# Performance work log

Hardware: AMD Instinct MI355X
Metric: run time of the kernel (lower is better)

Reference implementation:

```python
"""Hybrid decoder trunk: DEPTH layers, each a macaron pair of half-step SwiGLU FFNs around a
parallel two-branch token mixer (causal multi-scale pooling + chunked causal spatial gating),
with sandwich RMSNorm around every sub-layer.

Inputs : x (BATCH, SEQ, D_MODEL) float32 plus per-layer parameters stacked on a leading DEPTH axis.
Output : (BATCH, SEQ, D_MODEL).
"""
import jax, jax.numpy as jnp
from jax import lax

D_MODEL = 2048
BATCH = 4
SEQ = 4096
DEPTH = 4

D_FF = 5632
POOL_WINDOWS = (2, 4, 8, 16)
N_POOL_GROUPS = len(POOL_WINDOWS)
POOL_WIDTH = 1024
POOL_GROUP_DIM = POOL_WIDTH // N_POOL_GROUPS
SGU_HEADS = 8
SGU_HEAD_DIM = 128
SGU_WIDTH = SGU_HEADS * SGU_HEAD_DIM
CHUNK = 128
IN_PROJ_WIDTH = POOL_WIDTH + 2 * SGU_WIDTH + 2 * D_MODEL
MACARON_WEIGHT = 0.5
EPS = 1e-6


def rmsnorm(x, g):
    xf = x.astype(jnp.float32)
    var = jnp.mean(xf * xf, axis=-1, keepdims=True)
    return (xf * lax.rsqrt(var + EPS)).astype(x.dtype) * g


def swiglu(h, w_up, w_down):
    gate, up = jnp.split(h @ w_up, 2, axis=-1)
    return (jax.nn.silu(gate) * up) @ w_down


def pool_mixer(p, w_group, scale):
    """Causal multi-scale average pooling minus identity, per-group linear map, per-channel scale.
    p: (B, S, POOL_WIDTH); w_group: (G, C, C); scale: (POOL_WIDTH,)."""
    B, S, _ = p.shape
    maxw = POOL_WINDOWS[-1]
    pf = p.astype(jnp.float32)
    cs = jnp.cumsum(pf, axis=1)
    cs_pad = jnp.pad(cs, ((0, 0), (maxw, 0), (0, 0)))
    pos = jnp.arange(1, S + 1, dtype=jnp.int32)
    outs = []
    for g, w in enumerate(POOL_WINDOWS):
        sl = slice(g * POOL_GROUP_DIM, (g + 1) * POOL_GROUP_DIM)
        prev = cs_pad[:, maxw - w: maxw - w + S, sl]
        cnt = jnp.minimum(pos, w).astype(jnp.float32)[None, :, None]
        outs.append((cs[:, :, sl] - prev) / cnt - pf[:, :, sl])
    d = jnp.stack(outs, axis=2).astype(p.dtype)
    y = jnp.einsum('bsgc,gcd->bsgd', d, w_group)
    return y.reshape(B, S, POOL_WIDTH) * scale


def spatial_gating(u, v, v_gain, w_s, b_s):
    """Chunked causal spatial gating unit: u * (tril(W_s) v + b) within 128-position chunks.
    u, v: (B, S, SGU_WIDTH); w_s: (H, CHUNK, CHUNK); b_s: (H, CHUNK)."""
    B, S, _ = u.shape
    n_chunks = S // CHUNK
    v = rmsnorm(v, v_gain)
    vc = v.reshape(B, n_chunks, CHUNK, SGU_HEADS, SGU_HEAD_DIM)
    w = w_s * jnp.tril(jnp.ones((CHUNK, CHUNK), dtype=w_s.dtype))
    s = jnp.einsum('hts,bnshc->bnthc', w, vc) + b_s.T[None, None, :, :, None]
    return u * s.reshape(B, S, SGU_WIDTH)


def setup_inputs(seed: int = 0) -> dict:
    key = jax.random.key(seed)
    ks = jax.random.split(key, 32)
    L, D = DEPTH, D_MODEL

    def dense(k, shape, fan_in):
        return jax.random.normal(k, shape, jnp.float32) * (fan_in ** -0.5)

    def gain(k, shape):
        return 1.0 + 0.05 * jax.random.normal(k, shape, jnp.float32)

    return {
        "x": jax.random.normal(ks[0], (BATCH, SEQ, D), jnp.float32),
        "g_ffn1_pre": gain(ks[1], (L, D)),
        "w_ffn1_up": dense(ks[2], (L, D, 2 * D_FF), D),
        "w_ffn1_down": dense(ks[3], (L, D_FF, D), D_FF),
        "g_ffn1_post": gain(ks[4], (L, D)),
        "g_mix_pre": gain(ks[5], (L, D)),
        "w_in": dense(ks[6], (L, D, IN_PROJ_WIDTH), D),
        "pool_group_w": dense(ks[7], (L, N_POOL_GROUPS, POOL_GROUP_DIM, POOL_GROUP_DIM), POOL_GROUP_DIM),
        "pool_scale": gain(ks[8], (L, POOL_WIDTH)),
        "w_pool_out": dense(ks[9], (L, POOL_WIDTH, D), POOL_WIDTH),
        "sgu_v_gain": gain(ks[10], (L, SGU_WIDTH)),
        "sgu_w_s": dense(ks[11], (L, SGU_HEADS, CHUNK, CHUNK), CHUNK),
        "sgu_b_s": gain(ks[12], (L, SGU_HEADS, CHUNK)),
        "w_sgu_out": dense(ks[13], (L, SGU_WIDTH, D), SGU_WIDTH),
        "w_out": dense(ks[14], (L, D, D), D),
        "g_mix_post": gain(ks[15], (L, D)),
        "g_ffn2_pre": gain(ks[16], (L, D)),
        "w_ffn2_up": dense(ks[17], (L, D, 2 * D_FF), D),
        "w_ffn2_down": dense(ks[18], (L, D_FF, D), D_FF),
        "g_ffn2_post": gain(ks[19], (L, D)),
    }


def reference(x, g_ffn1_pre, w_ffn1_up, w_ffn1_down, g_ffn1_post, g_mix_pre, w_in,
              pool_group_w, pool_scale, w_pool_out, sgu_v_gain, sgu_w_s, sgu_b_s,
              w_sgu_out, w_out, g_mix_post, g_ffn2_pre, w_ffn2_up, w_ffn2_down, g_ffn2_post):
    splits = (POOL_WIDTH, POOL_WIDTH + SGU_WIDTH, POOL_WIDTH + 2 * SGU_WIDTH,
              POOL_WIDTH + 2 * SGU_WIDTH + D_MODEL)
    for i in range(DEPTH):
        f = swiglu(rmsnorm(x, g_ffn1_pre[i]), w_ffn1_up[i], w_ffn1_down[i])
        x = x + MACARON_WEIGHT * rmsnorm(f, g_ffn1_post[i])

        h = rmsnorm(x, g_mix_pre[i])
        p, u, v, ga, gb = jnp.split(h @ w_in[i], splits, axis=-1)
        y_a = pool_mixer(p, pool_group_w[i], pool_scale[i]) @ w_pool_out[i]
        y_b = spatial_gating(jax.nn.gelu(u), jax.nn.gelu(v), sgu_v_gain[i],
                             sgu_w_s[i], sgu_b_s[i]) @ w_sgu_out[i]
        m = jax.nn.sigmoid(ga) * y_a + jax.nn.sigmoid(gb) * y_b
        x = x + rmsnorm(m @ w_out[i], g_mix_post[i])

        f = swiglu(rmsnorm(x, g_ffn2_pre[i]), w_ffn2_up[i], w_ffn2_down[i])
        x = x + MACARON_WEIGHT * rmsnorm(f, g_ffn2_post[i])
    return x
```

## Files before the change

### kernel.hip

```cpp
#include <hip/hip_runtime.h>
#include <cstdio>
#include <cstdint>

#ifndef MK_ONE_LAUNCH
#define MK_ONE_LAUNCH 1
#endif

namespace pg8 {
#define PG8_LAS __attribute__((address_space(3)))
typedef unsigned short bf16_t;
typedef short bf16x8 __attribute__((ext_vector_type(8)));
typedef float f32x4 __attribute__((ext_vector_type(4)));
typedef float f32x2 __attribute__((ext_vector_type(2)));
typedef unsigned u32x4 __attribute__((ext_vector_type(4)));
typedef unsigned u32x2 __attribute__((ext_vector_type(2)));
constexpr int BM = 256, BK = 64, HALF = 128, HTB = HALF * BK * 2  , STAGE_BYTES = 8 * HTB, NXCD = 8, WGM = 8;

__host__ __device__ __forceinline__ int lds_byte(int r, int c) { const int st = (r >> 4) * 2 + (c >> 5), rr = r & 15, cc = c & 31, ob = rr * 64 + cc * 2; return st * 1024 + (ob ^ (((ob >> 9) & 1) << 5)); }
__host__ __device__ __forceinline__ void stage_rc(int b, int& R, int& C) { const int st = b / 1024, sb = b % 1024, swz = sb ^ (((sb >> 9) & 1) << 5); R = (st >> 1) * 16 + swz / 64; C = (st & 1) * 32 + (swz % 64) / 2; }
__host__ __device__ __forceinline__ int perm32(int rho) { const int n = rho >> 4, i = rho & 15; return 8 * (i >> 2) + 4 * n + (i & 3); }

struct Unit { int pm, pn; };
struct Gemm { const bf16_t* A; const bf16_t* Bt; int M, N, K, lda, ldb, a_pn_koff; };

// ... 103 lines not shown
        const int row0 = u.pm * BM + wr * 64 + fr, col0 = u.pn * BM + wc * 32 + 8 * fq;
#pragma unroll
        for (int ai = 0; ai < 2; ++ai)
#pragma unroll
            for (int m = 0; m < 4; ++m) { const size_t off = (size_t)(row0 + ai * HALF + m * 16) * 2048 + col0;
#pragma unroll
                for (int bj = 0; bj < 2; ++bj) { const u32x4 b = *(const u32x4*)(SGB + off + bj * HALF);
                    const f32x4 s0 = {fmaxf(bf_lo(b[0]), 1e-30f), fmaxf(bf_hi(b[0]), 1e-30f), fmaxf(bf_lo(b[1]), 1e-30f), fmaxf(bf_hi(b[1]), 1e-30f)};
                    const f32x4 s1 = {fmaxf(bf_lo(b[2]), 1e-30f), fmaxf(bf_hi(b[2]), 1e-30f), fmaxf(bf_lo(b[3]), 1e-30f), fmaxf(bf_hi(b[3]), 1e-30f)};
                    *(u32x4*)(O + off + bj * HALF) = pack8(acc[ai][bj][m][0] * s0, acc[ai][bj][m][1] * s1); } }
    }
};

template <class Epi, class Sched, bool ALIGN_EPI = false, bool SP2 = false>
__device__ __forceinline__ void gemm_phase(PG8_LAS unsigned char* lds, const Gemm g, const Sched& S, const Epi& E) {
    int tid = threadIdx.x; asm volatile("" : "+v"(tid));
    const int wid = __builtin_amdgcn_readfirstlane(tid >> 6), lane = tid & 63, wr = wid >> 2, wc = wid & 3, fr = lane & 15, fq = lane >> 4;
    const int K = g.K, nt = K / BK;
    unsigned voffA[2], voffB[2];
#pragma unroll
    for (int i = 0; i < 2; ++i) { int R, C; stage_rc(tid * 16 + i * 8192, R, C); const int Rb = Epi::PERM ? ((R & ~31) + perm32(R & 31)) : R;
        voffA[i] = (unsigned)(R * g.lda + C) * 2u; voffB[i] = (unsigned)(Rb * g.ldb + C) * 2u; }
    const size_t kstep = (size_t)(BK * 2);
    const size_t hstepA = (size_t)HALF * g.lda * 2, hstepB = (size_t)HALF * g.ldb * 2;
    const size_t tstepA = 2 * hstepA, tstepB = 2 * hstepB;
    const unsigned ldsw = (unsigned)wid * 1024u;
    const int aoff = lds_byte(wr * 64 + fr, fq * 8), boff = lds_byte(wc * 32 + fr, fq * 8);
#define PG8_SA(b, h) (((b) * 2 + (h)) * HTB)
#define PG8_SB(b, h) ((4 + (b) * 2 + (h)) * HTB)
#define PG8_STAGE(bufoff, gbase, voff) do { _Pragma("unroll") for (int _i = 0; _i < 2; ++_i) \
        __builtin_amdgcn_global_load_lds((const unsigned*)((const char*)(gbase) + (voff)[_i]), (PG8_LAS unsigned*)(lds + (bufoff) + ldsw + _i * 8192), 16, 0, 0); } while (0)
#define PG8_LDA(dst, b, h) do { _Pragma("unroll") for (int m = 0; m < 4; ++m) _Pragma("unroll") for (int k = 0; k < 2; ++k) dst[m][k] = *(const PG8_LAS bf16x8*)(lds + PG8_SA(b, h) + aoff + m * 2048 + k * 1024); } while (0)
#define PG8_LDB(dst, b, h) do { _Pragma("unroll") for (int n = 0; n < 2; ++n) _Pragma("unroll") for (int k = 0; k < 2; ++k) dst[n][k] = *(const PG8_LAS bf16x8*)(lds + PG8_SB(b, h) + boff + n * 2048 + k * 1024); } while (0)
#define PG8_MMA(ai, bj, At, Bt) do { __builtin_amdgcn_s_setprio(1); _Pragma("unroll") for (int m = 0; m < 4; ++m) _Pragma("unroll") for (int n = 0; n < 2; ++n) _Pragma("unroll") for (int k = 0; k < 2; ++k) \
        acc[ai][bj][m][n] = __builtin_amdgcn_mfma_f32_16x16x32_bf16(Bt[n][k], At[m][k], acc[ai][bj][m][n], 0, 0, 0); __builtin_amdgcn_s_setprio(0); } while (0)
#define PG8_WAIT_V(n) asm volatile("s_waitcnt vmcnt(" #n ")" ::: "memory")
#define PG8_WAIT_L(n) asm volatile("s_waitcnt lgkmcnt(" #n ")" ::: "memory")
#define PG8_BAR __builtin_amdgcn_s_barrier()
#define PG8_SCHED __builtin_amdgcn_sched_barrier(0)
#define PG8_UNIT_PTRS(u, pa, pb) do { const char* _a = (const char*)g.A + (size_t)(u).pm * tstepA + (size_t)(u).pn * (size_t)g.a_pn_koff * 2; const char* _b = (const char*)g.Bt + (size_t)(u).pn * tstepB; \
        if (Epi::SWAP && E.swapped(u)) { pa = _b; pb = _a; } else { pa = _a; pb = _b; } } while (0)
    Unit cur, nxt; int ui = 0;
    if (!S.next(0, cur)) return;
    f32x4 acc[2][2][4][2];
#pragma unroll
    for (int a = 0; a < 2; ++a)
#pragma unroll
        for (int b = 0; b < 2; ++b)
#pragma unroll
            for (int m = 0; m < 4; ++m)
#pragma unroll
                for (int n = 0; n < 2; ++n) acc[a][b][m][n] = (f32x4){0.f, 0.f, 0.f, 0.f};
    bf16x8 At[4][2], B0[2][2], B1[2][2];
    const char* cA; const char* cB; PG8_UNIT_PTRS(cur, cA, cB);
    S.a_ready(cur);
    if constexpr (SP2) {
        PG8_STAGE(PG8_SB(0, 0), cB, voffB); PG8_STAGE(PG8_SB(0, 1), cB + hstepB, voffB); PG8_STAGE(PG8_SA(0, 0), cA, voffA); PG8_STAGE(PG8_SA(0, 1), cA + hstepA, voffA);
        if (wr == 1) PG8_BAR;
        PG8_WAIT_V(2); PG8_BAR;
        PG8_STAGE(PG8_SB(1, 0), cB + kstep, voffB); PG8_STAGE(PG8_SA(1, 0), cA + kstep, voffA); PG8_STAGE(PG8_SB(1, 1), cB + hstepB + kstep, voffB);
        PG8_WAIT_V(6); PG8_BAR;
    } else {
        PG8_STAGE(PG8_SB(0, 0), cB, voffB); PG8_STAGE(PG8_SA(0, 0), cA, voffA); PG8_STAGE(PG8_SB(0, 1), cB + hstepB, voffB); PG8_STAGE(PG8_SA(0, 1), cA + hstepA, voffA);
        if (wr == 1) PG8_BAR;
        PG8_WAIT_V(4); PG8_BAR;
        PG8_STAGE(PG8_SB(1, 0), cB + kstep, voffB); PG8_STAGE(PG8_SA(1, 0), cA + kstep, voffA); PG8_STAGE(PG8_SB(1, 1), cB + hstepB + kstep, voffB);
        PG8_WAIT_V(6); PG8_BAR;
    }
    for (;;) {
        const bool has_next = S.next(ui + 1, nxt);
        const char* nA = cA; const char* nB = cB; if (has_next) PG8_UNIT_PTRS(nxt, nA, nB);
        for (int t = 0; t < nt; t += 2) {
            const bool last = (t == nt - 2);
            const char* a1 = cA + (size_t)(t + 1) * kstep;
            const char* a2 = last ? nA : cA + (size_t)(t + 2) * kstep; const char* b2 = last ? nB : cB + (size_t)(t + 2) * kstep;
            const char* a3 = a2 + kstep; const char* b3 = b2 + kstep;
            if (last && has_next) S.a_ready(nxt);
            if constexpr (Epi::MID) { if (t == (nt >> 1)) { int tz = threadIdx.x; asm volatile("" : "+v"(tz)); const int w2 = __builtin_amdgcn_readfirstlane(tz >> 6), l2 = tz & 63; E.mid(acc, cur, w2 >> 2, w2 & 3, l2 & 15, l2 >> 4); } }
            if constexpr (SP2) {
            PG8_LDB(B0, 0, 0); PG8_LDB(B1, 0, 1); PG8_SCHED; PG8_LDA(At, 0, 0); PG8_STAGE(PG8_SA(1, 1), a1 + hstepA, voffA);
            PG8_WAIT_V(8); PG8_WAIT_L(0); PG8_BAR; PG8_MMA(0, 0, At, B0); PG8_MMA(0, 1, At, B1); PG8_BAR; PG8_SCHED;
            PG8_LDA(At, 0, 1); PG8_STAGE(PG8_SB(0, 0), b2, voffB); PG8_STAGE(PG8_SB(0, 1), b2 + hstepB, voffB); PG8_STAGE(PG8_SA(0, 0), a2, voffA);
            PG8_WAIT_V(8); PG8_WAIT_L(0); PG8_BAR; PG8_MMA(1, 0, At, B0); PG8_MMA(1, 1, At, B1); PG8_BAR; PG8_SCHED;
            PG8_LDB(B0, 1, 0); PG8_LDB(B1, 1, 1); PG8_SCHED; PG8_LDA(At, 1, 0); PG8_STAGE(PG8_SA(0, 1), a2 + hstepA, voffA);
            PG8_WAIT_V(8); PG8_WAIT_L(0); PG8_BAR; PG8_MMA(0, 0, At, B0); PG8_MMA(0, 1, At, B1); PG8_BAR; PG8_SCHED;
            PG8_LDA(At, 1, 1); PG8_STAGE(PG8_SB(1, 0), b3, voffB); PG8_STAGE(PG8_SB(1, 1), b3 + hstepB, voffB); PG8_STAGE(PG8_SA(1, 0), a3, voffA);
            PG8_WAIT_V(8); PG8_WAIT_L(0); PG8_BAR; PG8_MMA(1, 0, At, B0); PG8_MMA(1, 1, At, B1); PG8_BAR; PG8_SCHED;
            } else {
            PG8_LDB(B0, 0, 0); PG8_SCHED; PG8_LDA(At, 0, 0); PG8_STAGE(PG8_SA(1, 1), a1 + hstepA, voffA);
            PG8_WAIT_L(8); PG8_BAR; PG8_WAIT_L(0); PG8_MMA(0, 0, At, B0); PG8_BAR; PG8_SCHED;
            PG8_LDB(B1, 0, 1); PG8_STAGE(PG8_SB(0, 0), b2, voffB);
            PG8_BAR; PG8_WAIT_L(0); PG8_MMA(0, 1, At, B1); PG8_BAR;
            PG8_LDA(At, 0, 1); PG8_STAGE(PG8_SA(0, 0), a2, voffA);
            PG8_BAR; PG8_WAIT_L(0); PG8_MMA(1, 0, At, B0); PG8_BAR; PG8_SCHED;
            PG8_STAGE(PG8_SB(0, 1), b2 + hstepB, voffB);
            PG8_WAIT_V(6); PG8_BAR; PG8_MMA(1, 1, At, B1); PG8_BAR;
            PG8_LDB(B0, 1, 0); PG8_SCHED; PG8_LDA(At, 1, 0); PG8_STAGE(PG8_SA(0, 1), a2 + hstepA, voffA);
            PG8_WAIT_L(8); PG8_BAR; PG8_WAIT_L(0); PG8_MMA(0, 0, At, B0); PG8_BAR; PG8_SCHED;
            PG8_LDB(B1, 1, 1); PG8_STAGE(PG8_SB(1, 0), b3, voffB);
            PG8_BAR; PG8_WAIT_L(0); PG8_MMA(0, 1, At, B1); PG8_BAR;
            PG8_LDA(At, 1, 1); PG8_STAGE(PG8_SA(1, 0), a3, voffA);
            PG8_BAR; PG8_WAIT_L(0); PG8_MMA(1, 0, At, B0); PG8_BAR; PG8_SCHED;
            PG8_STAGE(PG8_SB(1, 1), b3 + hstepB, voffB);
            PG8_WAIT_V(6); PG8_BAR; PG8_MMA(1, 1, At, B1); PG8_BAR;
            }
        }
        if constexpr (ALIGN_EPI) { if (wr == 0) PG8_BAR; }
        { int tz = threadIdx.x; asm volatile("" : "+v"(tz)); const int w2 = __builtin_amdgcn_readfirstlane(tz >> 6), l2 = tz & 63; E(acc, cur, w2 >> 2, w2 & 3, l2 & 15, l2 >> 4); }
        S.done(cur);
        if (!has_next) break;
#pragma unroll
        for (int a = 0; a < 2; ++a)
#pragma unroll
            for (int b = 0; b < 2; ++b)
#pragma unroll
                for (int m = 0; m < 4; ++m)
#pragma unroll
                    for (int n = 0; n < 2; ++n) acc[a][b][m][n] = (f32x4){0.f, 0.f, 0.f, 0.f};
        cur = nxt; cA = nA; cB = nB; ++ui;
        if constexpr (ALIGN_EPI) { if (wr == 1) PG8_BAR; }
    }
    PG8_WAIT_V(0);
    if constexpr (!ALIGN_EPI) { if (wr == 0) PG8_BAR; }
    PG8_BAR;
#undef PG8_SA
#undef PG8_SB
#undef PG8_STAGE
#undef PG8_LDA
#undef PG8_LDB
#undef PG8_MMA
#undef PG8_WAIT_V
#undef PG8_WAIT_L
#undef PG8_BAR
#undef PG8_SCHED
#undef PG8_UNIT_PTRS
}
}

constexpr int NWAVES = 8;
constexpr int BATCH = 4, SEQ = 4096, D = 2048, FF = 5632, NUP = 2 * FF, NIN = 7168, PW = 1024, SW = 1024, NL = 4;
constexpr int M = BATCH * SEQ;
constexpr float EPS = 1e-6f;
constexpr int N_PHASES = 2 + 11 * NL;

constexpr size_t MiB = 1u << 20;
constexpr size_t WS_CTL = 0, CTL_ZERO_BYTES = 1 * MiB;
constexpr size_t WS_W = 2 * MiB;
constexpr size_t LW_UP1 = 0, LW_DN1 = 44 * MiB, LW_WIN = 66 * MiB, LW_WG = 94 * MiB, LW_WPS = 94 * MiB + MiB / 2, LW_WO = 102 * MiB + MiB / 2, LW_UP2 = 110 * MiB + MiB / 2, LW_DN2 = 154 * MiB + MiB / 2;
constexpr size_t LW_STRIDE = 176 * MiB + MiB / 2;
static_assert((size_t)NUP * D * 2 == 44 * MiB && (size_t)D * FF * 2 == 22 * MiB && (size_t)NIN * D * 2 == 28 * MiB && (size_t)1024 * 256 * 2 == MiB / 2 && (size_t)D * D * 2 == 8 * MiB, "weight sizes");
constexpr size_t WS_H = WS_W + NL * LW_STRIDE;
constexpr size_t WS_F = WS_H + 64 * MiB;
constexpr size_t WS_R = WS_F + 64 * MiB;
constexpr size_t WS_ACT = WS_R;
constexpr size_t WS_P = WS_R, WS_U = WS_R + 32 * MiB, WS_VT = WS_R + 64 * MiB, WS_DP = WS_R + 96 * MiB, WS_SGA = WS_R + 128 * MiB, WS_SGB = WS_R + 192 * MiB, WS_YZ = WS_R + 256 * MiB, WS_MM = WS_R + 320 * MiB;
constexpr size_t WS_END = WS_R + 384 * MiB;
constexpr size_t WS_TPO = WS_R, WS_TGS = WS_R + 16 * MiB;
static_assert((size_t)M * FF * 2 <= 384 * MiB && WS_H == 708 * MiB, "ws map");
constexpr int CW_BAR = 4096;

constexpr int RING_OFF = 0, RING_BYTES = 131072;
constexpr int LDSCTL_OFF = RING_BYTES, MISC_OFF = LDSCTL_OFF + 320;
constexpr int LDS_BYTES = 147456;
static_assert(MISC_OFF + 128 <= LDS_BYTES, "LDS map");

#define GAS __attribute__((address_space(1)))
#define LAS __attribute__((address_space(3)))
typedef unsigned short bf16;
typedef unsigned v4u __attribute__((ext_vector_type(4)));
typedef unsigned v2u __attribute__((ext_vector_type(2)));
typedef float f32x4 __attribute__((ext_vector_type(4)));
typedef short bf16x8 __attribute__((ext_vector_type(8)));
typedef GAS unsigned gu32;
#define RLX_AGENT __ATOMIC_RELAXED, __HIP_MEMORY_SCOPE_AGENT
#define LDS_WAIT() asm volatile("s_waitcnt lgkmcnt(0)" ::: "memory")
#define VM_WAIT() asm volatile("s_waitcnt vmcnt(0)" ::: "memory")
__device__ __forceinline__ unsigned f2bf(float f) { unsigned u = __builtin_bit_cast(unsigned, f); return (u + 0x7fffu + ((u >> 16) & 1u)) >> 16; }
__device__ __forceinline__ unsigned pk2(float lo, float hi) { return f2bf(lo) | (f2bf(hi) << 16); }
__device__ __forceinline__ float bflo(unsigned w) { return __uint_as_float(w << 16); }
__device__ __forceinline__ float bfhi(unsigned w) { return __uint_as_float(w & 0xffff0000u); }

#define XB_TMO      128
#define XB_XCNT(j)  (256  + 64 * (j))
#define XB_XSUB(j)  (1280 + 64 * (j))
#define XB_XGEN(j)  (2304 + 64 * (j))
#define XB_TOP      3328
#define XB_TOPGEN   3392
#define XCD_BAR_WORDS 3456
#define XB_SPIN_CAP (1u << 18)

__device__ __forceinline__ unsigned xb_ld(unsigned* p)              { return __hip_atomic_load(p, __ATOMIC_RELAXED, __HIP_MEMORY_SCOPE_AGENT); }
__device__ __forceinline__ unsigned xb_add(unsigned* p, unsigned v) { return __hip_atomic_fetch_add(p, v, __ATOMIC_RELAXED, __HIP_MEMORY_SCOPE_AGENT); }
__device__ __forceinline__ unsigned xb_xcc_id() { return (unsigned)__builtin_amdgcn_s_getreg((3 << 11) | 20) & 0xFu; }
#define XB_SPIN(cond, bar) do { unsigned _sp = 0; while (cond) { __builtin_amdgcn_s_sleep(1); \
    if ((++_sp & 255u) == 0u) { if (xb_ld(&(bar)[XB_TMO])) break; if (_sp > XB_SPIN_CAP) { atomicAdd(&(bar)[XB_TMO], 1u); break; } } } } while (0)

struct XcdBarrier {
    unsigned* bar; unsigned x;
    volatile LAS unsigned* st;
};
__device__ __forceinline__ XcdBarrier xcd_barrier_post(unsigned* bar, volatile LAS unsigned* st) {
    XcdBarrier b; b.bar = bar; b.x = xb_xcc_id(); b.st = st;
    if (threadIdx.x == 0) (void)xb_add(&bar[XB_XCNT(b.x)], 1u);
    return b;
}
__device__ __forceinline__ void xcd_barrier_complete(unsigned* bar, unsigned x, unsigned& nloc, unsigned& nx) {
    const unsigned G = gridDim.x * gridDim.y * gridDim.z;
    unsigned sum, cnt, mine, sp = 0u;
    for (;;) {
        sum = 0u; cnt = 0u; mine = 0u;
#pragma unroll
        for (unsigned j = 0; j < 16; ++j) { const unsigned c = xb_ld(&bar[XB_XCNT(j)]); sum += c; cnt += (c > 0u) ? 1u : 0u; mine = (j == x) ? c : mine; }
        if (sum == G) break;
        __builtin_amdgcn_s_sleep(1);
        if ((++sp & 255u) == 0u) { if (xb_ld(&bar[XB_TMO])) break; if (sp > XB_SPIN_CAP) { atomicAdd(&bar[XB_TMO], 1u); break; } }
    }
    nloc = mine > 0u ? mine : 1u; nx = cnt > 0u ? cnt : 1u;
}
__device__ __forceinline__ void xcd_barrier(const XcdBarrier& b) {
    asm volatile("s_waitcnt vmcnt(0)" ::: "memory");
    __syncthreads();
    if (threadIdx.x == 0) {
        unsigned* bar = b.bar;
        __builtin_amdgcn_s_waitcnt(0);
        unsigned nloc = b.st[0], nx = b.st[1];
        if (nloc == 0u) { xcd_barrier_complete(bar, b.x, nloc, nx); b.st[0] = nloc; b.st[1] = nx; }
        const unsigned old = xb_add(&bar[XB_XSUB(b.x)], 1u);
        const unsigned gen = old / nloc;
        if (old + 1u == (gen + 1u) * nloc) {
            __builtin_amdgcn_fence(__ATOMIC_RELEASE, "agent");
            asm volatile("s_waitcnt vmcnt(0)" ::: "memory");
            const unsigned og = xb_add(&bar[XB_TOP], 1u);
            const unsigned tg = og / nx;
            if (og + 1u == (tg + 1u) * nx) xb_add(&bar[XB_TOPGEN], 1u);
            else XB_SPIN(xb_ld(&bar[XB_TOPGEN]) == tg, bar);
            __builtin_amdgcn_fence(__ATOMIC_ACQUIRE, "agent");
            xb_add(&bar[XB_XGEN(b.x)], 1u);
            asm volatile("s_waitcnt vmcnt(0)" ::: "memory");
        } else {
            XB_SPIN(xb_ld(&bar[XB_XGEN(b.x)]) == gen, bar);
            __builtin_amdgcn_fence(__ATOMIC_ACQUIRE, "agent");
            asm volatile("s_waitcnt vmcnt(0)" ::: "memory");
        }
    }
    __syncthreads();
}

struct Frame {
    LAS unsigned char* lds;
    volatile LAS unsigned* MISC;
    gu32* ctl;
    int vcu, G;
};
struct Lane { int tid, lane, wave; };
__device__ __forceinline__ Lane opaque_lane() { int t = threadIdx.x; asm volatile("" : "+v"(t)); Lane q; q.tid = t; q.lane = t & 63; q.wave = __builtin_amdgcn_readfirstlane(t >> 6); return q; }
__device__ __forceinline__ float wave_sum(float v) {
#pragma unroll
    for (int o = 1; o < 64; o <<= 1) v += __shfl_xor(v, o);
    return v;
}

__device__ __forceinline__ void p0_transpose_item(const float* W, int Ns, bf16* WT, int dld, int koff, int mode, LAS float* scr, int item, int lane) {
    const int nblk = Ns / 32, kb = item / nblk, nb = item % nblk, k0 = 64 * kb, n0 = 32 * nb;
    const int n0s = mode ? (((n0 >> 7) & 1) * FF + (n0 >> 8) * 128 + (n0 & 127)) : n0;
#pragma unroll 8
    for (int i = 0; i < 32; ++i) { const int kk = 2 * i + (lane >> 5); scr[kk * 33 + (lane & 31)] = W[(size_t)(k0 + kk) * Ns + n0s + (lane & 31)]; }
    LDS_WAIT(); asm volatile("" ::: "memory");
    const int c = lane & 7;
#pragma unroll
    for (int j = 0; j < 4; ++j) { const int n = (lane >> 3) + 8 * j; const LAS float* s = scr + (8 * c) * 33 + n;
        v4u o; o.x = pk2(s[0 * 33], s[1 * 33]); o.y = pk2(s[2 * 33], s[3 * 33]); o.z = pk2(s[4 * 33], s[5 * 33]); o.w = pk2(s[6 * 33], s[7 * 33]);
        *(v4u*)(WT + (size_t)(n0 + n) * dld + koff + k0 + 8 * c) = o; }
    LDS_WAIT(); asm volatile("" ::: "memory");
}

struct Args { const float* in[20]; float* out; unsigned char* ws; int ph_lo, ph_hi; };

__device__ __forceinline__ void p0_prologue(Frame& F, const Args& args) {
    const Lane T = opaque_lane();
    LAS float* scr = (LAS float*)(F.lds + RING_OFF + T.wave * 16384);
    const int gw = F.vcu * NWAVES + T.wave, NGW = F.G * NWAVES;
    constexpr int I_UP = (D / 64) * (NUP / 32), I_DN = (FF / 64) * (D / 32), I_IN = (D / 64) * (NIN / 32), I_G = 4 * 256 * 256 / 2048, I_PO = (PW / 64) * (D / 32), I_SO = I_PO, I_O = (D / 64) * (D / 32);
    constexpr int PER_LAYER = 2 * I_UP + 2 * I_DN + I_IN + I_G + I_PO + I_SO + I_O;
    constexpr int NITEMS = NL * PER_LAYER;
    for (int it = gw; it < NITEMS; it += NGW) {
        const int l = it / PER_LAYER; int r = it % PER_LAYER;
        unsigned char* wl = args.ws + WS_W + (size_t)l * LW_STRIDE;
        if (r < I_UP) { p0_transpose_item(args.in[2] + (size_t)l * D * NUP, NUP, (bf16*)(wl + LW_UP1), D, 0, 1, scr, r, T.lane); continue; } r -= I_UP;
        if (r < I_DN) { p0_transpose_item(args.in[3] + (size_t)l * FF * D, D, (bf16*)(wl + LW_DN1), FF, 0, 0, scr, r, T.lane); continue; } r -= I_DN;
        if (r < I_IN) { p0_transpose_item(args.in[6] + (size_t)l * D * NIN, NIN, (bf16*)(wl + LW_WIN), D, 0, 0, scr, r, T.lane); continue; } r -= I_IN;
        if (r < I_G)  {
                        const float* src = args.in[7] + (size_t)l * 262144 + (size_t)r * 2048; const float* sc = args.in[8] + (size_t)l * PW + (r >> 5) * 256 + 4 * T.lane;
                        bf16* dst = (bf16*)(args.ws + WS_TGS + (size_t)l * (MiB / 2)) + (size_t)r * 2048; const f32x4 sv = *(const f32x4*)sc;
#pragma unroll
                        for (int p = 0; p < 8; ++p) { const f32x4 v = *(const f32x4*)(src + p * 256 + 4 * T.lane) * sv; v2u o; o.x = pk2(v.x, v.y); o.y = pk2(v.z, v.w); *(v2u*)(dst + p * 256 + 4 * T.lane) = o; }
                        continue; } r -= I_G;
        if (r < I_PO) { p0_transpose_item(args.in[9] + (size_t)l * PW * D, D, (bf16*)(args.ws + WS_TPO + (size_t)l * 4 * MiB), 1024, 0, 0, scr, r, T.lane); continue; } r -= I_PO;
        if (r < I_SO) { p0_transpose_item(args.in[13] + (size_t)l * SW * D, D, (bf16*)(wl + LW_WPS), 2048, 1024, 0, scr, r, T.lane); continue; } r -= I_SO;
        if (r < I_O)  { p0_transpose_item(args.in[14] + (size_t)l * D * D, D, (bf16*)(wl + LW_WO), D, 0, 0, scr, r, T.lane); continue; } r -= I_O;
        if (r < I_UP) { p0_transpose_item(args.in[17] + (size_t)l * D * NUP, NUP, (bf16*)(wl + LW_UP2), D, 0, 1, scr, r, T.lane); continue; } r -= I_UP;
        p0_transpose_item(args.in[18] + (size_t)l * FF * D, D, (bf16*)(wl + LW_DN2), FF, 0, 0, scr, r, T.lane);
    }
}

__device__ __forceinline__ void norm_phase(Frame& F, const float* xin, float* xout, const bf16* Fb, const float* gpost, float wgt, const float* gnext, bf16* H) {
    const Lane T = opaque_lane();
    const int gw = F.vcu * NWAVES + T.wave, NGW = F.G * NWAVES;
    for (int m = gw; m < M; m += NGW) {
        const f32x4* xr = (const f32x4*)(xin + (size_t)m * D) + T.lane;
        f32x4 x[8];
#pragma unroll
        for (int j = 0; j < 8; ++j) x[j] = xr[64 * j];
        if (Fb) {
            const v2u* fr = (const v2u*)(Fb + (size_t)m * D) + T.lane;
            f32x4 f[8]; float ss = 0.f;
#pragma unroll
            for (int j = 0; j < 8; ++j) { const v2u w = fr[64 * j]; f[j] = (f32x4){bflo(w.x), bfhi(w.x), bflo(w.y), bfhi(w.y)}; ss += (f[j].x * f[j].x + f[j].y * f[j].y) + (f[j].z * f[j].z + f[j].w * f[j].w); }
            const float rs = wgt * __builtin_amdgcn_rsqf(wave_sum(ss) * (1.f / D) + EPS);
            f32x4* xo = (f32x4*)(xout + (size_t)m * D) + T.lane;
#pragma unroll
            for (int j = 0; j < 8; ++j) { const f32x4 g = ((const f32x4*)gpost)[64 * j + T.lane]; x[j] = x[j] + (f[j] * rs) * g; xo[64 * j] = x[j]; }
        }
        if (gnext) {
            float s2 = 0.f;
#pragma unroll
            for (int j = 0; j < 8; ++j) s2 += (x[j].x * x[j].x + x[j].y * x[j].y) + (x[j].z * x[j].z + x[j].w * x[j].w);
            const float rx = __builtin_amdgcn_rsqf(wave_sum(s2) * (1.f / D) + EPS);
            v2u* ho = (v2u*)(H + (size_t)m * D) + T.lane;
#pragma unroll
            for (int j = 0; j < 8; ++j) { const f32x4 g = ((const f32x4*)gnext)[64 * j + T.lane]; const f32x4 v = (x[j] * rx) * g; v2u w; w.x = pg8::cvt_pk_bf16(v.x, v.y); w.y = pg8::cvt_pk_bf16(v.z, v.w); ho[64 * j] = w; }
        }
    }
}

__device__ __forceinline__ void pool_unit(Frame& F, const bf16* P, bf16* DP, int unit) {
    const Lane T = opaque_lane();
    const int cgi = T.tid & 127, tq = T.tid >> 7, c0 = cgi * 8, w = 2 << (cgi >> 5);
    const int ms = unit * 64 + tq * 16, tl0 = ms & (SEQ - 1);
    float S[8];
#pragma unroll
    for (int k = 0; k < 8; ++k) S[k] = 0.f;
    for (int j = 1; j < w; ++j) if (tl0 - j >= 0) { const v4u q = *(const v4u*)(P + (size_t)(ms - j) * PW + c0);
#pragma unroll
        for (int k = 0; k < 4; ++k) { S[2 * k] += bflo(q[k]); S[2 * k + 1] += bfhi(q[k]); } }
    for (int i = 0; i < 16; ++i) {
        const v4u q = *(const v4u*)(P + (size_t)(ms + i) * PW + c0);
        float cur[8];
#pragma unroll
        for (int k = 0; k < 4; ++k) { cur[2 * k] = bflo(q[k]); cur[2 * k + 1] = bfhi(q[k]); }
        const int cnt = (tl0 + i + 1) < w ? (tl0 + i + 1) : w; const float inv = 1.0f / (float)cnt;
        float d[8];
#pragma unroll
        for (int k = 0; k < 8; ++k) { S[k] += cur[k]; d[k] = S[k] * inv - cur[k]; }
        v4u o; o.x = pg8::cvt_pk_bf16(d[0], d[1]); o.y = pg8::cvt_pk_bf16(d[2], d[3]); o.z = pg8::cvt_pk_bf16(d[4], d[5]); o.w = pg8::cvt_pk_bf16(d[6], d[7]);
        *(v4u*)(DP + (size_t)(ms + i) * 2048 + c0) = o;
        if (tl0 + i - w + 1 >= 0) { const v4u r = *(const v4u*)(P + (size_t)(ms + i - w + 1) * PW + c0);
#pragma unroll
            for (int k = 0; k < 4; ++k) { S[2 * k] -= bflo(r[k]); S[2 * k + 1] -= bfhi(r[k]); } }
    }
}

constexpr int SGU_WP = 0, SGU_PITCH = 272, SGU_RSTD = 128 * SGU_PITCH, SGU_RED = SGU_RSTD + 512;
__device__ __forceinline__ void sgu_unit(Frame& F, const bf16* VT, const bf16* U, bf16* YZ, const float* Ws, const float* bs, const float* gain, int unit) {
    const Lane T = opaque_lane();
    const int hg = unit & 1, cn = unit >> 1, m0 = cn * 128;
    LAS unsigned char* L = F.lds + RING_OFF;
    LAS float* rstd = (LAS float*)(L + SGU_RSTD); LAS float* red = (LAS float*)(L + SGU_RED);
    { const int tg = T.tid & 15, cg = T.tid >> 4;
      float ss[8];
#pragma unroll
      for (int k = 0; k < 8; ++k) ss[k] = 0.f;
      const bf16* vt = VT + (size_t)(cg * 32) * M + m0 + 8 * tg;
#pragma unroll 8
      for (int c = 0; c < 32; ++c) { const v4u q = *(const v4u*)(vt + (size_t)c * M);
#pragma unroll
          for (int k = 0; k < 4; ++k) { const float lo = bflo(q[k]), hi = bfhi(q[k]); ss[2 * k] += lo * lo; ss[2 * k + 1] += hi * hi; } }
#pragma unroll
      for (int k = 0; k < 8; ++k) { ss[k] += __shfl_xor(ss[k], 16); ss[k] += __shfl_xor(ss[k], 32); }
      if (T.lane < 16) {
#pragma unroll
          for (int k = 0; k < 8; ++k) red[T.wave * 128 + 8 * tg + k] = ss[k]; }
      __syncthreads();
      if (T.tid < 128) { float s = 0.f;
#pragma unroll
          for (int wv = 0; wv < 8; ++wv) s += red[wv * 128 + T.tid];
          rstd[T.tid] = __builtin_amdgcn_rsqf(s * (1.f / SW) + EPS); }
      __syncthreads();
    }
    const int fr = T.lane & 15, fq = T.lane >> 4;
    for (int hh = 0; hh < 4; ++hh) {
        const int h = hg * 4 + hh;
        { const float* Wh = Ws + (size_t)h * 16384; const int t = T.tid >> 2, sb = (T.tid & 3) * 32;
#pragma unroll
          for (int q = 0; q < 4; ++q) { const int s0 = sb + 8 * q;
              const f32x4 w0 = *(const f32x4*)(Wh + t * 128 + s0), w1 = *(const f32x4*)(Wh + t * 128 + s0 + 4);
              const f32x4 r0 = *(const LAS f32x4*)(rstd + s0), r1 = *(const LAS f32x4*)(rstd + s0 + 4);
              float v[8];
#pragma unroll
              for (int j = 0; j < 4; ++j) { v[j] = (s0 + j <= t) ? w0[j] * r0[j] : 0.f; v[4 + j] = (s0 + 4 + j <= t) ? w1[j] * r1[j] : 0.f; }
              v4u o; o.x = pg8::cvt_pk_bf16(v[0], v[1]); o.y = pg8::cvt_pk_bf16(v[2], v[3]); o.z = pg8::cvt_pk_bf16(v[4], v[5]); o.w = pg8::cvt_pk_bf16(v[6], v[7]);
              *(LAS v4u*)(L + SGU_WP + t * SGU_PITCH + s0 * 2) = o; } }
        __syncthreads();
        const int cbase = h * 128 + 16 * T.wave;
        bf16x8 xf[4];
#pragma unroll
        for (int ks = 0; ks < 4; ++ks) xf[ks] = *(const bf16x8*)(VT + (size_t)(cbase + fr) * M + m0 + ks * 32 + 8 * fq);
        f32x4 acc[8];
#pragma unroll
        for (int jt = 0; jt < 8; ++jt) { acc[jt] = (f32x4){0.f, 0.f, 0.f, 0.f};
#pragma unroll
            for (int ks = 0; ks < 4; ++ks) if (32 * ks <= 16 * jt + 15) { const bf16x8 yf = *(const LAS bf16x8*)(L + SGU_WP + (16 * jt + fr) * SGU_PITCH + (ks * 32 + 8 * fq) * 2);
                acc[jt] = __builtin_amdgcn_mfma_f32_16x16x32_bf16(xf[ks], yf, acc[jt], 0, 0, 0); } }
        const int c4 = cbase + 4 * fq; const f32x4 g4 = *(const f32x4*)(gain + c4);
#pragma unroll
        for (int jt = 0; jt < 8; ++jt) { const int t = 16 * jt + fr; const size_t m = (size_t)(m0 + t);
            const float bias = bs[h * 128 + t]; const v2u uu = *(const v2u*)(U + m * SW + c4);
            const float z0 = bflo(uu.x) * (acc[jt][0] * g4[0] + bias), z1 = bfhi(uu.x) * (acc[jt][1] * g4[1] + bias), z2 = bflo(uu.y) * (acc[jt][2] * g4[2] + bias), z3 = bfhi(uu.y) * (acc[jt][3] * g4[3] + bias);
            v2u o; o.x = pg8::cvt_pk_bf16(z0, z1); o.y = pg8::cvt_pk_bf16(z2, z3);
            *(v2u*)(YZ + m * 2048 + 1024 + c4) = o; }
        __syncthreads();
    }
}

#ifndef PG8_SP2
#define PG8_SP2 true
#endif
#ifndef PG8_ALIGN
#define PG8_ALIGN true
#endif

__global__ void __launch_bounds__(NWAVES * 64, 2) mk_fwd(Args args) {
    extern __shared__ __attribute__((aligned(16))) unsigned char lds[];
    Frame F;
    F.lds = (LAS unsigned char*)lds;
    F.MISC = (volatile LAS unsigned*)(F.lds + MISC_OFF);
    F.G = gridDim.x; { const int bx = blockIdx.x; F.vcu = (F.G % 8 == 0) ? (bx % 8) * (F.G / 8) + bx / 8 : bx; }
    unsigned char* ws = args.ws;
    F.ctl = (gu32*)(ws + WS_CTL);
    for (int u = threadIdx.x; u < (LDS_BYTES - LDSCTL_OFF) / 4; u += NWAVES * 64) ((LAS unsigned*)(F.lds + LDSCTL_OFF))[u] = 0u;
    __syncthreads();
    const int lo = args.ph_lo, hi = args.ph_hi;
    XcdBarrier bar; bar.bar = (unsigned*)(F.ctl + CW_BAR); bar.x = 0; bar.st = nullptr;
    if (hi - lo > 1) bar = xcd_barrier_post((unsigned*)(F.ctl + CW_BAR), F.MISC + 8);
#define IN(k) (lo <= (k) && (k) < hi)
#define SEAM(k) do { if (IN(k) && IN((k) + 1)) xcd_barrier(bar); } while (0)

    bf16* const Hb = (bf16*)(ws + WS_H); bf16* const Fb = (bf16*)(ws + WS_F); bf16* const ACT = (bf16*)(ws + WS_ACT);
    bf16* const Pb = (bf16*)(ws + WS_P); bf16* const Ub = (bf16*)(ws + WS_U); bf16* const VT = (bf16*)(ws + WS_VT);
    bf16* const SGA = (bf16*)(ws + WS_SGA); bf16* const SGB = (bf16*)(ws + WS_SGB); bf16* const YZ = (bf16*)(ws + WS_YZ); bf16* const MM = (bf16*)(ws + WS_MM);

    if (IN(0)) { p0_prologue(F, args); norm_phase(F, args.in[0], nullptr, nullptr, nullptr, 0.f, args.in[1], Hb); }
    SEAM(0);
    if (IN(1)) {
        const int fl = (int)blockIdx.x >> 5;
        if (fl < NL) {
            pg8::Gemm g{(const bf16*)(ws + WS_TPO + (size_t)fl * 4 * MiB), (const bf16*)(ws + WS_TGS + (size_t)fl * (MiB / 2)), D, PW, 256, PW, 256, 256}; pg8::StaticOrder S; S.init(D, PW, 32, (int)blockIdx.x & 31);
            pg8::EpiBf16S E{(bf16*)(ws + WS_W + (size_t)fl * LW_STRIDE + LW_WPS), 2048, nullptr};
            pg8::gemm_phase<pg8::EpiBf16S, pg8::StaticOrder, PG8_ALIGN, PG8_SP2>(F.lds + RING_OFF, g, S, E);
        }
    }
    SEAM(1);

    for (int s = 0; s < 2 * NL; ++s) {
        const int l = s >> 1, second = s & 1, pb = 2 + 11 * l + (second ? 8 : 0);
        unsigned char* wl = ws + WS_W + (size_t)l * LW_STRIDE;
        if (IN(pb)) {
            pg8::Gemm g{Hb, (const bf16*)(wl + (second ? LW_UP2 : LW_UP1)), M, NUP, D, D, D, 0}; pg8::StaticOrder S; S.init(M, NUP, F.G, (int)blockIdx.x);
            pg8::EpiSwiGLU E{ACT, FF};
            pg8::gemm_phase<pg8::EpiSwiGLU, pg8::StaticOrder, PG8_ALIGN, PG8_SP2>(F.lds + RING_OFF, g, S, E);
        }
        SEAM(pb);
        if (IN(pb + 1)) {
            pg8::Gemm g{ACT, (const bf16*)(wl + (second ? LW_DN2 : LW_DN1)), M, D, FF, FF, FF, 0}; pg8::StaticOrder S; S.init(M, D, F.G, (int)blockIdx.x);
            pg8::EpiBf16S E{Fb, D, nullptr};
            pg8::gemm_phase<pg8::EpiBf16S, pg8::StaticOrder, PG8_ALIGN, PG8_SP2>(F.lds + RING_OFF, g, S, E);
        }
        SEAM(pb + 1);
        if (IN(pb + 2)) {
            const float* xin = (s == 0) ? args.in[0] : args.out;
            const float* gpost = (second ? args.in[19] : args.in[4]) + (size_t)l * D;
            const float* gnext = second ? (l + 1 < NL ? args.in[1] + (size_t)(l + 1) * D : nullptr) : args.in[5] + (size_t)l * D;
            norm_phase(F, xin, args.out, Fb, gpost, 0.5f, gnext, Hb);
        }
        SEAM(pb + 2);
        if (!second) {
            if (IN(pb + 3)) {
                pg8::Gemm g{Hb, (const bf16*)(wl + LW_WIN), M, NIN, D, D, D, 0}; pg8::StaticOrder S; S.init(M, NIN, F.G, (int)blockIdx.x);
                pg8::EpiInProj E{Pb, Ub, VT, SGA, SGB, M};
                pg8::gemm_phase<pg8::EpiInProj, pg8::StaticOrder, PG8_ALIGN, PG8_SP2>(F.lds + RING_OFF, g, S, E);
            }
            SEAM(pb + 3);
            if (IN(pb + 4)) {
                for (int u = F.vcu; u < M / 64; u += F.G) pool_unit(F, Pb, YZ, u);
                for (int u = F.vcu; u < 2 * (M / 128); u += F.G)
                    sgu_unit(F, VT, Ub, YZ, args.in[11] + (size_t)l * 8 * 16384, args.in[12] + (size_t)l * 8 * 128, args.in[10] + (size_t)l * SW, u);
            }
            SEAM(pb + 4);
            if (IN(pb + 5)) {
                pg8::Gemm g{YZ, (const bf16*)(wl + LW_WPS), M, D, 2048, 2048, 2048, 0}; pg8::StaticOrder S; S.init(M, D, F.G, (int)blockIdx.x);
                pg8::EpiGate E{SGA, SGB, MM};
                pg8::gemm_phase<pg8::EpiGate, pg8::StaticOrder, PG8_ALIGN, PG8_SP2>(F.lds + RING_OFF, g, S, E);
            }
            SEAM(pb + 5);
            if (IN(pb + 6)) {
                pg8::Gemm g{MM, (const bf16*)(wl + LW_WO), M, D, D, D, D, 0}; pg8::StaticOrder S; S.init(M, D, F.G, (int)blockIdx.x);
                pg8::EpiBf16S E{Fb, D, nullptr};
                pg8::gemm_phase<pg8::EpiBf16S, pg8::StaticOrder, PG8_ALIGN, PG8_SP2>(F.lds + RING_OFF, g, S, E);
            }
            SEAM(pb + 6);
            if (IN(pb + 7)) norm_phase(F, args.out, args.out, Fb, args.in[15] + (size_t)l * D, 1.0f, args.in[16] + (size_t)l * D, Hb);
            SEAM(pb + 7);
        }
    }
#undef IN
#undef SEAM
}

extern "C" void kernel_launch(void* const* d_in, const int* in_sizes, int n_in, void* d_out, int out_size, void* d_ws, size_t ws_size, hipStream_t stream) {
    static int grid = 0;
    if (grid == 0) {
        if (n_in != 20 || in_sizes[0] != M * D || out_size != M * D || ws_size < WS_END) { fprintf(stderr, "kernel_launch: shape/workspace mismatch: n_in %d in0 %d out %d ws %zu (need %zu)\n", n_in, n_in > 0 ? in_sizes[0] : -1, out_size, ws_size, (size_t)WS_END); grid = -1; return; }
        int dev = 0, cus = 0, per_cu = 0;
        if (hipGetDevice(&dev) != hipSuccess || hipDeviceGetAttribute(&cus, hipDeviceAttributeMultiprocessorCount, dev) != hipSuccess) { fprintf(stderr, "kernel_launch: device query failed\n"); grid = -1; return; }
        if (hipFuncSetAttribute((const void*)mk_fwd, hipFuncAttributeMaxDynamicSharedMemorySize, LDS_BYTES) != hipSuccess) { fprintf(stderr, "kernel_launch: hipFuncSetAttribute failed\n"); grid = -1; return; }
        if (hipOccupancyMaxActiveBlocksPerMultiprocessor(&per_cu, (const void*)mk_fwd, NWAVES * 64, LDS_BYTES) != hipSuccess || per_cu < 1) { fprintf(stderr, "kernel_launch: occupancy query reports %d workgroups per CU\n", per_cu); per_cu = 1; }
        (void)hipGetLastError();
        grid = cus;
    }
    if (grid < 0) return;
    if (hipMemsetAsync((char*)d_ws + WS_CTL, 0, CTL_ZERO_BYTES, stream) != hipSuccess) { fprintf(stderr, "kernel_launch: memset failed\n"); return; }
    Args a{};
    for (int i = 0; i < 20; ++i) a.in[i] = (const float*)d_in[i];
    a.out = (float*)d_out; a.ws = (unsigned char*)d_ws;
#if MK_ONE_LAUNCH
    a.ph_lo = 0; a.ph_hi = N_PHASES;
    hipLaunchKernelGGL(mk_fwd, dim3(grid), dim3(NWAVES * 64), LDS_BYTES, stream, a);
#else
    for (int p = 0; p < N_PHASES; ++p) { a.ph_lo = p; a.ph_hi = p + 1; hipLaunchKernelGGL(mk_fwd, dim3(grid), dim3(NWAVES * 64), LDS_BYTES, stream, a); }
#endif
    const hipError_t le = hipPeekAtLastError();
    if (le != hipSuccess) fprintf(stderr, "kernel_launch: launch failed: %s\n", hipGetErrorName(le));
}
```

Measured before the change: 11.83 ms.

## Replace grid-wide barriers with row-local quad barriers when CU layout is uniform

When the 256 workgroups are spread evenly as 32 per XCD, each workgroup is reassigned a (gx, gr) identity from its XCD and arrival rank. GEMM tiles, norm rows and pool/SGU units are then mapped so that data dependencies between phases stay within small groups of four workgroups. Most phase seams switch from the two-level grid barrier to a four-workgroup counter barrier. The pool input buffer is double-buffered by layer parity and the activation buffer moves to its own region, so phases across the relaxed seams do not overwrite data still being read. This is meant to cut global barrier latency and straggler waits, at the risk of subtle race conditions and a larger workspace.

```diff
diff --git a/kernel.hip b/kernel.hip
--- a/kernel.hip
+++ b/kernel.hip
@@ -279,12 +279,12 @@
 constexpr size_t WS_H = WS_W + NL * LW_STRIDE;
 constexpr size_t WS_F = WS_H + 64 * MiB;
 constexpr size_t WS_R = WS_F + 64 * MiB;
-constexpr size_t WS_ACT = WS_R;
-constexpr size_t WS_P = WS_R, WS_U = WS_R + 32 * MiB, WS_VT = WS_R + 64 * MiB, WS_DP = WS_R + 96 * MiB, WS_SGA = WS_R + 128 * MiB, WS_SGB = WS_R + 192 * MiB, WS_YZ = WS_R + 256 * MiB, WS_MM = WS_R + 320 * MiB;
-constexpr size_t WS_END = WS_R + 384 * MiB;
+constexpr size_t WS_P = WS_R, WS_U = WS_R + 32 * MiB, WS_VT = WS_R + 64 * MiB, WS_P1 = WS_R + 96 * MiB, WS_SGA = WS_R + 128 * MiB, WS_SGB = WS_R + 192 * MiB, WS_YZ = WS_R + 256 * MiB, WS_MM = WS_R + 320 * MiB;
+constexpr size_t WS_ACT = WS_R + 384 * MiB;
+constexpr size_t WS_END = WS_ACT + 176 * MiB;
 constexpr size_t WS_TPO = WS_R, WS_TGS = WS_R + 16 * MiB;
-static_assert((size_t)M * FF * 2 <= 384 * MiB && WS_H == 708 * MiB, "ws map");
-constexpr int CW_BAR = 4096;
+static_assert((size_t)M * FF * 2 == 176 * MiB && WS_H == 708 * MiB, "ws map");
+constexpr int CW_BAR = 4096, CW_QUAD = 8192;
 
 constexpr int RING_OFF = 0, RING_BYTES = 131072;
 constexpr int LDSCTL_OFF = RING_BYTES, MISC_OFF = LDSCTL_OFF + 320;
@@ -328,39 +328,41 @@
 };
 __device__ __forceinline__ XcdBarrier xcd_barrier_post(unsigned* bar, volatile LAS unsigned* st) {
     XcdBarrier b; b.bar = bar; b.x = xb_xcc_id(); b.st = st;
-    if (threadIdx.x == 0) (void)xb_add(&bar[XB_XCNT(b.x)], 1u);
+    if (threadIdx.x == 0) st[2] = xb_add(&bar[XB_XCNT(b.x)], 1u);
     return b;
 }
-__device__ __forceinline__ void xcd_barrier_complete(unsigned* bar, unsigned x, unsigned& nloc, unsigned& nx) {
+__device__ __forceinline__ void xcd_barrier_complete(unsigned* bar, unsigned x, unsigned& nloc, unsigned& nx, unsigned& uni) {
     const unsigned G = gridDim.x * gridDim.y * gridDim.z;
     unsigned sum, cnt, mine, sp = 0u;
     for (;;) {
-        sum = 0u; cnt = 0u; mine = 0u;
-#pragma unroll
-        for (unsigned j = 0; j < 16; ++j) { const unsigned c = xb_ld(&bar[XB_XCNT(j)]); sum += c; cnt += (c > 0u) ? 1u : 0u; mine = (j == x) ? c : mine; }
+        sum = 0u; cnt = 0u; mine = 0u; uni = 1u;
+#pragma unroll
+        for (unsigned j = 0; j < 16; ++j) { const unsigned c = xb_ld(&bar[XB_XCNT(j)]); sum += c; cnt += (c > 0u) ? 1u : 0u; mine = (j == x) ? c : mine; if (c != (j < 8u ? 32u : 0u)) uni = 0u; }
         if (sum == G) break;
         __builtin_amdgcn_s_sleep(1);
         if ((++sp & 255u) == 0u) { if (xb_ld(&bar[XB_TMO])) break; if (sp > XB_SPIN_CAP) { atomicAdd(&bar[XB_TMO], 1u); break; } }
     }
-    nloc = mine > 0u ? mine : 1u; nx = cnt > 0u ? cnt : 1u;
-}
-__device__ __forceinline__ void xcd_barrier(const XcdBarrier& b) {
+    nloc = mine > 0u ? mine : 1u; nx = cnt > 0u ? cnt : 1u; if (sum != G) uni = 0u;
+}
+__device__ __forceinline__ void xcd_barrier(const XcdBarrier& b, const bool local) {
     asm volatile("s_waitcnt vmcnt(0)" ::: "memory");
     __syncthreads();
     if (threadIdx.x == 0) {
         unsigned* bar = b.bar;
         __builtin_amdgcn_s_waitcnt(0);
         unsigned nloc = b.st[0], nx = b.st[1];
-        if (nloc == 0u) { xcd_barrier_complete(bar, b.x, nloc, nx); b.st[0] = nloc; b.st[1] = nx; }
+        if (nloc == 0u) { unsigned uni; xcd_barrier_complete(bar, b.x, nloc, nx, uni); b.st[0] = nloc; b.st[1] = nx; b.st[3] = uni; }
         const unsigned old = xb_add(&bar[XB_XSUB(b.x)], 1u);
         const unsigned gen = old / nloc;
         if (old + 1u == (gen + 1u) * nloc) {
             __builtin_amdgcn_fence(__ATOMIC_RELEASE, "agent");
             asm volatile("s_waitcnt vmcnt(0)" ::: "memory");
+            if (!local) {
             const unsigned og = xb_add(&bar[XB_TOP], 1u);
             const unsigned tg = og / nx;
             if (og + 1u == (tg + 1u) * nx) xb_add(&bar[XB_TOPGEN], 1u);
             else XB_SPIN(xb_ld(&bar[XB_TOPGEN]) == tg, bar);
+            }
             __builtin_amdgcn_fence(__ATOMIC_ACQUIRE, "agent");
             xb_add(&bar[XB_XGEN(b.x)], 1u);
             asm volatile("s_waitcnt vmcnt(0)" ::: "memory");
@@ -373,11 +375,26 @@
     __syncthreads();
 }
 
+__device__ __forceinline__ void quad_barrier(unsigned* cnt, unsigned* tmo) {
+    asm volatile("s_waitcnt vmcnt(0)" ::: "memory");
+    __syncthreads();
+    if (threadIdx.x == 0) {
+        __builtin_amdgcn_s_waitcnt(0);
+        const unsigned old = xb_add(cnt, 1u), target = (old / 4u + 1u) * 4u;
+        unsigned sp = 0;
+        while (xb_ld(cnt) < target) { __builtin_amdgcn_s_sleep(1); if ((++sp & 255u) == 0u) { if (xb_ld(tmo)) break; if (sp > XB_SPIN_CAP) { atomicAdd(tmo, 1u); break; } } }
+        __builtin_amdgcn_fence(__ATOMIC_ACQUIRE, "agent");
+        asm volatile("s_waitcnt vmcnt(0)" ::: "memory");
+    }
+    __syncthreads();
+}
+
 struct Frame {
     LAS unsigned char* lds;
     volatile LAS unsigned* MISC;
     gu32* ctl;
     int vcu, G;
+    int gx, gr, grp;
 };
 struct Lane { int tid, lane, wave; };
 __device__ __forceinline__ Lane opaque_lane() { int t = threadIdx.x; asm volatile("" : "+v"(t)); Lane q; q.tid = t; q.lane = t & 63; q.wave = __builtin_amdgcn_readfirstlane(t >> 6); return q; }
@@ -432,8 +449,10 @@
 
 __device__ __forceinline__ void norm_phase(Frame& F, const float* xin, float* xout, const bf16* Fb, const float* gpost, float wgt, const float* gnext, bf16* H) {
     const Lane T = opaque_lane();
-    const int gw = F.vcu * NWAVES + T.wave, NGW = F.G * NWAVES;
-    for (int m = gw; m < M; m += NGW) {
+    const int gw = F.vcu * NWAVES + T.wave, NGW = F.G * NWAVES, lw = 256 * (F.gr & 7) + 64 * (F.gr >> 3) + T.wave;
+    for (int i = 0; ; ++i) {
+        const int m = F.grp ? (2048 * F.gx + lw + 8 * i) : (gw + NGW * i);
+        if (F.grp ? (i >= 8) : (m >= M)) break;
         const f32x4* xr = (const f32x4*)(xin + (size_t)m * D) + T.lane;
         f32x4 x[8];
 #pragma unroll
@@ -570,14 +589,24 @@
     XcdBarrier bar; bar.bar = (unsigned*)(F.ctl + CW_BAR); bar.x = 0; bar.st = nullptr;
     if (hi - lo > 1) bar = xcd_barrier_post((unsigned*)(F.ctl + CW_BAR), F.MISC + 8);
 #define IN(k) (lo <= (k) && (k) < hi)
-#define SEAM(k) do { if (IN(k) && IN((k) + 1)) xcd_barrier(bar); } while (0)
+#define SEAM_G(k) do { if (IN(k) && IN((k) + 1)) xcd_barrier(bar, false); } while (0)
+#define SEAM_L(k) do { if (IN(k) && IN((k) + 1)) { if (lmode) quad_barrier(qcnt, (unsigned*)(F.ctl + CW_BAR) + XB_TMO); else xcd_barrier(bar, false); } } while (0)
+    unsigned* qcnt = (unsigned*)(F.ctl + CW_QUAD);
+    F.gx = (int)blockIdx.x & 7; F.gr = (int)blockIdx.x >> 3; F.grp = 0;
+    bool lmode = false; int cid = (int)blockIdx.x;
 
     bf16* const Hb = (bf16*)(ws + WS_H); bf16* const Fb = (bf16*)(ws + WS_F); bf16* const ACT = (bf16*)(ws + WS_ACT);
-    bf16* const Pb = (bf16*)(ws + WS_P); bf16* const Ub = (bf16*)(ws + WS_U); bf16* const VT = (bf16*)(ws + WS_VT);
+    bf16* const Ub = (bf16*)(ws + WS_U); bf16* const VT = (bf16*)(ws + WS_VT);
     bf16* const SGA = (bf16*)(ws + WS_SGA); bf16* const SGB = (bf16*)(ws + WS_SGB); bf16* const YZ = (bf16*)(ws + WS_YZ); bf16* const MM = (bf16*)(ws + WS_MM);
 
     if (IN(0)) { p0_prologue(F, args); norm_phase(F, args.in[0], nullptr, nullptr, nullptr, 0.f, args.in[1], Hb); }
-    SEAM(0);
+    SEAM_G(0);
+    if (hi - lo > 1) {
+        const unsigned rk = F.MISC[10], uni = F.MISC[11];
+        lmode = (__builtin_amdgcn_readfirstlane(uni) == 1u) && F.G == 256;
+        if (lmode) { F.gx = (int)bar.x; F.gr = (int)__builtin_amdgcn_readfirstlane(rk); cid = F.gr * 8 + F.gx; qcnt += 64 * (F.gx * 8 + (F.gr & 7)); }
+    }
+    F.grp = (F.G == 256);
     if (IN(1)) {
         const int fl = (int)blockIdx.x >> 5;
         if (fl < NL) {
@@ -586,61 +615,63 @@
             pg8::gemm_phase<pg8::EpiBf16S, pg8::StaticOrder, PG8_ALIGN, PG8_SP2>(F.lds + RING_OFF, g, S, E);
         }
     }
-    SEAM(1);
+    SEAM_G(1);
 
     for (int s = 0; s < 2 * NL; ++s) {
         const int l = s >> 1, second = s & 1, pb = 2 + 11 * l + (second ? 8 : 0);
         unsigned char* wl = ws + WS_W + (size_t)l * LW_STRIDE;
         if (IN(pb)) {
-            pg8::Gemm g{Hb, (const bf16*)(wl + (second ? LW_UP2 : LW_UP1)), M, NUP, D, D, D, 0}; pg8::StaticOrder S; S.init(M, NUP, F.G, (int)blockIdx.x);
+            pg8::Gemm g{Hb, (const bf16*)(wl + (second ? LW_UP2 : LW_UP1)), M, NUP, D, D, D, 0}; pg8::StaticOrder S; S.init(M, NUP, F.G, cid);
             pg8::EpiSwiGLU E{ACT, FF};
             pg8::gemm_phase<pg8::EpiSwiGLU, pg8::StaticOrder, PG8_ALIGN, PG8_SP2>(F.lds + RING_OFF, g, S, E);
         }
-        SEAM(pb);
+        SEAM_L(pb);
         if (IN(pb + 1)) {
-            pg8::Gemm g{ACT, (const bf16*)(wl + (second ? LW_DN2 : LW_DN1)), M, D, FF, FF, FF, 0}; pg8::StaticOrder S; S.init(M, D, F.G, (int)blockIdx.x);
+            pg8::Gemm g{ACT, (const bf16*)(wl + (second ? LW_DN2 : LW_DN1)), M, D, FF, FF, FF, 0}; pg8::StaticOrder S; S.init(M, D, F.G, cid);
             pg8::EpiBf16S E{Fb, D, nullptr};
             pg8::gemm_phase<pg8::EpiBf16S, pg8::StaticOrder, PG8_ALIGN, PG8_SP2>(F.lds + RING_OFF, g, S, E);
         }
-        SEAM(pb + 1);
+        SEAM_L(pb + 1);
         if (IN(pb + 2)) {
             const float* xin = (s == 0) ? args.in[0] : args.out;
             const float* gpost = (second ? args.in[19] : args.in[4]) + (size_t)l * D;
             const float* gnext = second ? (l + 1 < NL ? args.in[1] + (size_t)(l + 1) * D : nullptr) : args.in[5] + (size_t)l * D;
             norm_phase(F, xin, args.out, Fb, gpost, 0.5f, gnext, Hb);
         }
-        SEAM(pb + 2);
+        SEAM_L(pb + 2);
         if (!second) {
             if (IN(pb + 3)) {
-                pg8::Gemm g{Hb, (const bf16*)(wl + LW_WIN), M, NIN, D, D, D, 0}; pg8::StaticOrder S; S.init(M, NIN, F.G, (int)blockIdx.x);
-                pg8::EpiInProj E{Pb, Ub, VT, SGA, SGB, M};
+                pg8::Gemm g{Hb, (const bf16*)(wl + LW_WIN), M, NIN, D, D, D, 0}; pg8::StaticOrder S; S.init(M, NIN, F.G, cid);
+                pg8::EpiInProj E{(bf16*)(ws + ((l & 1) ? WS_P1 : WS_P)), Ub, VT, SGA, SGB, M};
                 pg8::gemm_phase<pg8::EpiInProj, pg8::StaticOrder, PG8_ALIGN, PG8_SP2>(F.lds + RING_OFF, g, S, E);
             }
-            SEAM(pb + 3);
+            SEAM_G(pb + 3);
             if (IN(pb + 4)) {
-                for (int u = F.vcu; u < M / 64; u += F.G) pool_unit(F, Pb, YZ, u);
-                for (int u = F.vcu; u < 2 * (M / 128); u += F.G)
+                const int u0 = F.grp ? 32 * F.gx + 4 * (F.gr & 7) + (F.gr >> 3) : F.vcu;
+                for (int u = u0; u < M / 64; u += F.G) pool_unit(F, (const bf16*)(ws + ((l & 1) ? WS_P1 : WS_P)), YZ, u);
+                for (int u = u0; u < 2 * (M / 128); u += F.G)
                     sgu_unit(F, VT, Ub, YZ, args.in[11] + (size_t)l * 8 * 16384, args.in[12] + (size_t)l * 8 * 128, args.in[10] + (size_t)l * SW, u);
             }
-            SEAM(pb + 4);
+            SEAM_L(pb + 4);
             if (IN(pb + 5)) {
-                pg8::Gemm g{YZ, (const bf16*)(wl + LW_WPS), M, D, 2048, 2048, 2048, 0}; pg8::StaticOrder S; S.init(M, D, F.G, (int)blockIdx.x);
+                pg8::Gemm g{YZ, (const bf16*)(wl + LW_WPS), M, D, 2048, 2048, 2048, 0}; pg8::StaticOrder S; S.init(M, D, F.G, cid);
                 pg8::EpiGate E{SGA, SGB, MM};
                 pg8::gemm_phase<pg8::EpiGate, pg8::StaticOrder, PG8_ALIGN, PG8_SP2>(F.lds + RING_OFF, g, S, E);
             }
-            SEAM(pb + 5);
+            SEAM_L(pb + 5);
             if (IN(pb + 6)) {
-                pg8::Gemm g{MM, (const bf16*)(wl + LW_WO), M, D, D, D, D, 0}; pg8::StaticOrder S; S.init(M, D, F.G, (int)blockIdx.x);
+                pg8::Gemm g{MM, (const bf16*)(wl + LW_WO), M, D, D, D, D, 0}; pg8::StaticOrder S; S.init(M, D, F.G, cid);
                 pg8::EpiBf16S E{Fb, D, nullptr};
                 pg8::gemm_phase<pg8::EpiBf16S, pg8::StaticOrder, PG8_ALIGN, PG8_SP2>(F.lds + RING_OFF, g, S, E);
             }
-            SEAM(pb + 6);
+            SEAM_L(pb + 6);
             if (IN(pb + 7)) norm_phase(F, args.out, args.out, Fb, args.in[15] + (size_t)l * D, 1.0f, args.in[16] + (size_t)l * D, Hb);
-            SEAM(pb + 7);
+            SEAM_L(pb + 7);
         }
     }
 #undef IN
-#undef SEAM
+#undef SEAM_G
+#undef SEAM_L
 }
 
 extern "C" void kernel_launch(void* const* d_in, const int* in_sizes, int n_in, void* d_out, int out_size, void* d_ws, size_t ws_size, hipStream_t stream) {
```

Measured after the change: 11.77 ms. Within noise of the previous version (-0.5%).
